# Optimization experiments

Measured on AMD Instinct MI355X. Metric: run time of the kernel, lower is better.

## Reference

```python
"""Hybrid decoder trunk: 4 interleaved layers (MLA, RWKV-7, MLA, RWKV-7), each a single SiLU-gated mixer sub-layer with a 4-head memory cross-attention head group.

Inputs:  x (BATCH, SEQ, D_MODEL) float32, mem (BATCH, 256, D_MODEL) float32,
         positions (BATCH, SEQ) int32 plus per-layer parameters.
Output:  (BATCH, SEQ, D_MODEL) float32, after the final RMSNorm.
"""
import jax
import jax.numpy as jnp
from jax import lax

D_MODEL = 1024
BATCH = 4
SEQ = 8192
DEPTH = 4

N_MEM = 256
X_HEADS = 4
X_HEAD_DIM = 128
X_WIDTH = X_HEADS * X_HEAD_DIM
MLA_HEADS = 12
QK_NOPE = 128
QK_ROPE = 64
V_HEAD = 128
Q_LORA = 384
KV_LORA = 256
ROPE_THETA = 10000.0
MIX_WIDTH = MLA_HEADS * V_HEAD
INNER = MIX_WIDTH + X_WIDTH
RWKV_HEAD = 64
RWKV_HEADS = MIX_WIDTH // RWKV_HEAD
DECAY_LORA = 64
ICLR_LORA = 64
GN_EPS = 64e-5
NORM_EPS = 1e-6
Q_BLOCK = 128
N_MIXERS = 2
N_MLA = (DEPTH + 1) // 2
N_RWKV = DEPTH // 2
MLA_IN = Q_LORA + KV_LORA + QK_ROPE + X_WIDTH + INNER
RWKV_SHIFT = 3 * MIX_WIDTH + DECAY_LORA + ICLR_LORA
RWKV_IN = RWKV_SHIFT + X_WIDTH + INNER


def split_cols(u, sizes):
    out, start = [], 0
    for n in sizes:
        out.append(u[..., start:start + n])
        start += n
    return out


def rmsnorm(x, g):
    xf = x.astype(jnp.float32)
    y = xf * lax.rsqrt(jnp.mean(xf * xf, axis=-1, keepdims=True) + NORM_EPS)
    return (y * g.astype(jnp.float32)).astype(x.dtype)


def rope_tables(positions):
    inv_freq = ROPE_THETA ** (-jnp.arange(0, QK_ROPE, 2, dtype=jnp.float32) / QK_ROPE)
    ang = positions.astype(jnp.float32)[..., None] * inv_freq
    return jnp.cos(ang), jnp.sin(ang)


def apply_rope(x, cos, sin):
    cos = cos.astype(x.dtype)
    sin = sin.astype(x.dtype)
    x1, x2 = x[..., 0::2], x[..., 1::2]
    return jnp.stack([x1 * cos - x2 * sin, x1 * sin + x2 * cos], axis=-1).reshape(x.shape)


def causal_block_attention(q_nope, q_rope, k_nope, k_rope, v):
    B, S, H, _ = q_nope.shape
    n_blocks = S // Q_BLOCK
    scale = (QK_NOPE + QK_ROPE) ** -0.5
    key_idx = jnp.arange(S)

    def to_blocks(t):
        return jnp.moveaxis(t.reshape(B, n_blocks, Q_BLOCK, *t.shape[2:]), 1, 0)

    def one_block(args):
        qn, qr, blk = args
        s = (jnp.einsum('bqhd,bkhd->bhqk', qn, k_nope)
             + jnp.einsum('bqhr,bkr->bhqk', qr, k_rope)).astype(jnp.float32) * scale
        q_idx = blk * Q_BLOCK + jnp.arange(Q_BLOCK)
        s = jnp.where(key_idx[None, :] <= q_idx[:, None], s, -jnp.inf)
        p = jax.nn.softmax(s, axis=-1).astype(v.dtype)
        return jnp.einsum('bhqk,bkhd->bqhd', p, v)

    out = lax.map(one_block, (to_blocks(q_nope), to_blocks(q_rope), jnp.arange(n_blocks)))
    return jnp.moveaxis(out, 0, 1).reshape(B, S, H * V_HEAD)


def mla_mixer(c_q, c_kv, k_rope_raw, cos, sin, q_norm_g, kv_norm_g, w_uq, w_ukv):
    B, S, _ = c_q.shape
    q = (rmsnorm(c_q, q_norm_g) @ w_uq).reshape(B, S, MLA_HEADS, QK_NOPE + QK_ROPE)
    q_nope = q[..., :QK_NOPE]
    q_rope = apply_rope(q[..., QK_NOPE:], cos[:, :, None, :], sin[:, :, None, :])
    kv = (rmsnorm(c_kv, kv_norm_g) @ w_ukv).reshape(B, S, MLA_HEADS, QK_NOPE + V_HEAD)
    k_nope, v = kv[..., :QK_NOPE], kv[..., QK_NOPE:]
    k_rope = apply_rope(k_rope_raw, cos, sin)
    return causal_block_attention(q_nope, q_rope, k_nope, k_rope, v)


def rwkv7_scan(r, w, k, v, kk, a):
    B, S, H, N = r.shape

    def step(state, inp):
        r_t, w_t, k_t, v_t, kk_t, a_t = inp
        sa = jnp.einsum('bhvk,bhk->bhv', state, -kk_t)
        state = (state * w_t[:, :, None, :]
                 + sa[..., None] * (kk_t * a_t)[:, :, None, :]
                 + v_t[..., None] * k_t[:, :, None, :])
        return state, jnp.einsum('bhvk,bhk->bhv', state, r_t)

    xs = tuple(jnp.moveaxis(t, 1, 0) for t in (r, w, k, v, kk, a))
    _, y = lax.scan(step, jnp.zeros((B, H, N, N), jnp.float32), xs)
    return jnp.moveaxis(y, 0, 1)


def rwkv7_mixer(u_shift, mu, w0, w2, a0, a2, k_k, k_a, r_k, gn_w, gn_b):
    B, S, _ = u_shift.shape
    f32 = jnp.float32
    u = u_shift.astype(f32)
    u_prev = jnp.pad(u[:, :-1], ((0, 0), (1, 0), (0, 0)))
    u = u + (u_prev - u) * mu.astype(f32)
    r, k, v, wd, ad = split_cols(u, (MIX_WIDTH, MIX_WIDTH, MIX_WIDTH, DECAY_LORA, ICLR_LORA))
    w = -jax.nn.softplus(-(w0.astype(f32) + jnp.tanh(wd) @ w2.astype(f32))) - 0.5
    decay = jnp.exp(-jnp.exp(w))
    a = jax.nn.sigmoid(a0.astype(f32) + ad @ a2.astype(f32))

    def heads(t):
        return t.reshape(B, S, RWKV_HEADS, RWKV_HEAD)

    kk = heads(k * k_k.astype(f32))
    kk = kk / jnp.maximum(jnp.linalg.norm(kk, axis=-1, keepdims=True), 1e-12)
    k = k * (1.0 + (a - 1.0) * k_a.astype(f32))
    r, decay, k, v, a = heads(r), heads(decay), heads(k), heads(v), heads(a)
    y = rwkv7_scan(r, decay, k, v, kk, a)
    mean = jnp.mean(y, axis=-1, keepdims=True)
    var = jnp.mean(jnp.square(y - mean), axis=-1, keepdims=True)
    y = (y - mean) * lax.rsqrt(var + GN_EPS)
    y = y * gn_w.astype(f32).reshape(RWKV_HEADS, RWKV_HEAD) + gn_b.astype(f32).reshape(RWKV_HEADS, RWKV_HEAD)
    bonus = jnp.sum(r * k * r_k.astype(f32).reshape(RWKV_HEADS, RWKV_HEAD), axis=-1, keepdims=True) * v
    return (y + bonus).reshape(B, S, MIX_WIDTH).astype(u_shift.dtype)


def memory_attention(q, mem_k, mem_v):
    B, S = q.shape[:2]
    s = jnp.einsum('bshd,bmhd->bhsm', q, mem_k).astype(jnp.float32) * X_HEAD_DIM ** -0.5
    p = jax.nn.softmax(s, axis=-1).astype(mem_v.dtype)
    return jnp.einsum('bhsm,bmhd->bshd', p, mem_v).reshape(B, S, X_WIDTH)


def setup_inputs(seed: int = 0) -> dict:
    key = jax.random.key(seed)
    ks = iter(jax.random.split(key, 32))

    def nrm(shape, scale):
        return scale * jax.random.normal(next(ks), shape, jnp.float32)

    def gain(shape):
        return 1.0 + nrm(shape, 0.02)

    def unif(shape, lo, hi):
        return jax.random.uniform(next(ks), shape, jnp.float32, lo, hi)

    x = nrm((BATCH, SEQ, D_MODEL), 1.0)
    mem = nrm((BATCH, N_MEM, D_MODEL), 1.0)
    offset = jax.random.randint(next(ks), (BATCH, 1), 0, 4096, dtype=jnp.int32)
    positions = (offset + jnp.arange(SEQ, dtype=jnp.int32)[None, :]).astype(jnp.int32)
    return {
        'x': x,
        'mem': mem,
        'positions': positions,
        'norm_g': gain((DEPTH, D_MODEL)),
        'mem_norm_g': gain((DEPTH, D_MODEL)),
        'w_mem_kv': nrm((DEPTH, D_MODEL, 2 * X_WIDTH), D_MODEL ** -0.5),
        'w_in_mla': nrm((N_MLA, D_MODEL, MLA_IN), D_MODEL ** -0.5),
        'mla_q_norm_g': gain((N_MLA, Q_LORA)),
        'mla_kv_norm_g': gain((N_MLA, KV_LORA)),
        'mla_w_uq': nrm((N_MLA, Q_LORA, MLA_HEADS * (QK_NOPE + QK_ROPE)), Q_LORA ** -0.5),
        'mla_w_ukv': nrm((N_MLA, KV_LORA, MLA_HEADS * (QK_NOPE + V_HEAD)), KV_LORA ** -0.5),
        'w_in_rwkv': nrm((N_RWKV, D_MODEL, RWKV_IN), D_MODEL ** -0.5),
        'rwkv_mu': unif((N_RWKV, RWKV_SHIFT), 0.0, 1.0),
        'rwkv_w0': unif((N_RWKV, MIX_WIDTH), -6.0, -1.0),
        'rwkv_w2': nrm((N_RWKV, DECAY_LORA, MIX_WIDTH), 0.1 * DECAY_LORA ** -0.5),
        'rwkv_a0': nrm((N_RWKV, MIX_WIDTH), 0.1),
        'rwkv_a2': nrm((N_RWKV, ICLR_LORA, MIX_WIDTH), 0.1 * ICLR_LORA ** -0.5),
        'rwkv_k_k': 0.85 + nrm((N_RWKV, MIX_WIDTH), 0.02),
        'rwkv_k_a': gain((N_RWKV, MIX_WIDTH)),
        'rwkv_r_k': nrm((N_RWKV, MIX_WIDTH), 0.1),
        'rwkv_gn_w': gain((N_RWKV, MIX_WIDTH)),
        'rwkv_gn_b': nrm((N_RWKV, MIX_WIDTH), 0.02),
        'w_out': nrm((DEPTH, INNER, D_MODEL), INNER ** -0.5),
        'final_g': gain((D_MODEL,)),
    }


def reference(x, mem, positions, norm_g, mem_norm_g, w_mem_kv, w_in_mla, mla_q_norm_g,
              mla_kv_norm_g, mla_w_uq, mla_w_ukv, w_in_rwkv, rwkv_mu, rwkv_w0, rwkv_w2,
              rwkv_a0, rwkv_a2, rwkv_k_k, rwkv_k_a, rwkv_r_k, rwkv_gn_w, rwkv_gn_b,
              w_out, final_g):
    B, S, _ = x.shape
    M = mem.shape[1]
    cos, sin = rope_tables(positions)
    for i in range(DEPTH):
        h = rmsnorm(x, norm_g[i])
        m = rmsnorm(mem, mem_norm_g[i])
        mem_k, mem_v = split_cols(m @ w_mem_kv[i], (X_WIDTH, X_WIDTH))
        mem_k = mem_k.reshape(B, M, X_HEADS, X_HEAD_DIM)
        mem_v = mem_v.reshape(B, M, X_HEADS, X_HEAD_DIM)
        j = i // N_MIXERS
        if i % N_MIXERS == 0:
            u = h @ w_in_mla[j]
            c_q, c_kv, k_rope_raw, q_mem, gate = split_cols(
                u, (Q_LORA, KV_LORA, QK_ROPE, X_WIDTH, INNER))
            mix = mla_mixer(c_q, c_kv, k_rope_raw, cos, sin, mla_q_norm_g[j],
                            mla_kv_norm_g[j], mla_w_uq[j], mla_w_ukv[j])
        else:
            u = h @ w_in_rwkv[j]
            u_shift, q_mem, gate = split_cols(u, (RWKV_SHIFT, X_WIDTH, INNER))
            mix = rwkv7_mixer(u_shift, rwkv_mu[j], rwkv_w0[j], rwkv_w2[j], rwkv_a0[j],
                              rwkv_a2[j], rwkv_k_k[j], rwkv_k_a[j], rwkv_r_k[j],
                              rwkv_gn_w[j], rwkv_gn_b[j])
        mem_out = memory_attention(q_mem.reshape(B, S, X_HEADS, X_HEAD_DIM), mem_k, mem_v)
        y = jnp.concatenate([mix, mem_out], axis=-1) * jax.nn.silu(gate)
        x = x + y @ w_out[i]
    return rmsnorm(x, final_g)
```

## Files before the change

kernel.hip:

```cpp
#include <hip/hip_runtime.h>
#include <hip/hip_cooperative_groups.h>
#include <cstdio>
#include <cstring>
namespace cg = cooperative_groups;

#define PROBE_MASK 0
#define EXTRA_SYNCS 0
#define HYP1 0
#define HYP2 0
#define HYP3 0
#define HYP4 0
#define HYP5 0
#define HYP6 0
#ifndef MULTI_LAUNCH
#define MULTI_LAUNCH 0
#endif

#define DI __device__ __forceinline__
typedef unsigned short u16;
typedef __attribute__((ext_vector_type(8))) short bf16x8;
typedef __attribute__((ext_vector_type(16))) float f32x16;
typedef __attribute__((ext_vector_type(2))) __bf16 bf2_t;
typedef __attribute__((ext_vector_type(2))) float f2_t;
typedef __attribute__((ext_vector_type(4))) unsigned u32x4;
// ... 71 lines not shown
DI void transpose_tile(const float* __restrict__ src, u16* __restrict__ dst, int K, int N, int tk, int tn, int drow, float* tile) {
  const int tid = otid();
  __syncthreads();
#pragma unroll
  for (int i = 0; i < 4; ++i) {
    int kr = (tid >> 4) + 16 * i, nc = (tid & 15) * 4;
    float4 v = *(const float4*)(src + (size_t)(tk * 64 + kr) * N + tn * 64 + nc);
    tile[kr * 65 + nc] = v.x; tile[kr * 65 + nc + 1] = v.y; tile[kr * 65 + nc + 2] = v.z; tile[kr * 65 + nc + 3] = v.w;
  }
  __syncthreads();
#pragma unroll
  for (int i = 0; i < 2; ++i) {
    int n = (tid >> 3) + 32 * i, kc = (tid & 7) * 8;
    float f[8];
#pragma unroll
    for (int e = 0; e < 8; ++e) f[e] = tile[(kc + e) * 65 + n];
    *(uint4*)(dst + (size_t)(drow + n) * K + tk * 64 + kc) = pack8(f);
  }
}

DI void rms_row_bf16(const float* __restrict__ src, const float* __restrict__ g, u16* __restrict__ dst, int lane) {
  float4 v[4]; float ss = 0.f;
#pragma unroll
  for (int i = 0; i < 4; ++i) { v[i] = *(const float4*)(src + i * 256 + lane * 4); ss += v[i].x * v[i].x + v[i].y * v[i].y + v[i].z * v[i].z + v[i].w * v[i].w; }
  ss = wave_sum(ss);
  float rs = rsqrtf(ss * (1.f / 1024.f) + 1e-6f);
#pragma unroll
  for (int i = 0; i < 4; ++i) {
    float4 gg = *(const float4*)(g + i * 256 + lane * 4);
    uint2 o; o.x = pack2(v[i].x * rs * gg.x, v[i].y * rs * gg.y); o.y = pack2(v[i].z * rs * gg.z, v[i].w * rs * gg.w);
    *(uint2*)(dst + i * 256 + lane * 4) = o;
  }
}

DI void phase_prep(const Params& p, char* smem) {
  const int tid = otid(), G = gridDim.x, bid = blockIdx.x;
  char* ws = p.ws;
  if (bid == 0) for (int i = tid; i < 1024; i += 256) ((int*)(ws + OFF_CNT))[i] = 0;
  float* tile = (float*)smem;
  for (int g0 = bid; g0 < 9168; g0 += G) {
    int g = g0;
    const float* src = nullptr; u16* dst = nullptr; int K = 0, N = 0; size_t dstr = 0; bool ukv = false;
    if (g < 1024) { src = p.w_mem_kv; dst = (u16*)(ws + OFF_WT_MEMKV); K = 1024; N = 1024; dstr = 1024ull * 1024; }
    else if ((g -= 1024) < 1632) { src = p.w_in_mla; dst = (u16*)(ws + OFF_WT_INMLA); K = 1024; N = 3264; dstr = 3328ull * 1024; }
    else if ((g -= 1632) < 432) { src = p.w_uq; dst = (u16*)(ws + OFF_WT_UQ); K = 384; N = 2304; dstr = 2304ull * 384; }
    else if ((g -= 432) < 384) { src = p.w_ukv; dst = (u16*)(ws + OFF_WT_UKV); K = 256; N = 3072; dstr = 3072ull * 256; ukv = true; }
    else if ((g -= 384) < 3648) { src = p.w_in_rwkv; dst = (u16*)(ws + OFF_WT_INRW); K = 1024; N = 7296; dstr = 7296ull * 1024; }
    else { g -= 3648; src = p.w_out; dst = (u16*)(ws + OFF_WT_OUT); K = 2048; N = 1024; dstr = 1024ull * 2048; }
    int ntn = N >> 6, per = (K >> 6) * ntn;
    int m = g / per, t = g - m * per;
    int tk = t / ntn, tn = t - tk * ntn;
    int drow = tn * 64;
    if (ukv) { const int hd = drow >> 8, dd = drow & 255; drow = (dd < 128) ? (hd * 128 + dd) : (1536 + hd * 128 + dd - 128); }
    transpose_tile(src + (size_t)m * K * N, dst + (size_t)m * dstr, K, N, tk, tn, drow, tile);
  }
  for (int i = bid * 256 + tid; i < 2 * 64 * 1024 / 8; i += G * 256) {
    int m = i / (64 * 1024 / 8), r = i - m * (64 * 1024 / 8);
    uint4 z; z.x = z.y = z.z = z.w = 0u;
    *(uint4*)((u16*)(ws + OFF_WT_INMLA) + (size_t)m * 3328 * 1024 + 3264ull * 1024 + (size_t)r * 8) = z;
  }
  for (int i = bid * 256 + tid; i < SHIFTW / 8; i += G * 256) { uint4 z; z.x = z.y = z.z = z.w = 0u; *(uint4*)((u16*)(ws + OFF_BND) + 4 * SHIFTW + i * 8) = z; }
  float* cs = (float*)(ws + OFF_COS); float* sn = (float*)(ws + OFF_SIN);
  for (int i = bid * 256 + tid; i < 32768 * 32; i += G * 256) {
    int tk = i >> 5, pi = i & 31;
    float inv_freq = (float)exp2(-(double)(2 * pi) / 64.0 * 13.287712379549449);
    float ang = (float)p.pos[tk] * inv_freq;
    double rev = (double)ang * 0.15915494309189535;
    float fr = (float)(rev - rint(rev));
    cs[i] = __builtin_amdgcn_cosf(fr); sn[i] = __builtin_amdgcn_sinf(fr);
  }
  const int w = tid >> 6, lane = tid & 63;
  for (int row = bid * 4 + w; row < 4096; row += G * 4) {
    int L = row >> 10, m = row & 1023;
    rms_row_bf16(p.mem + (size_t)m * 1024, p.mem_norm_g + L * 1024, (u16*)(ws + OFF_MEMH) + (size_t)row * 1024, lane);
  }
}

DI void phase_norm(const Params& p, int L, int c) {
  const int tid = otid(), w = tid >> 6, lane = tid & 63;
  const bool rw = L & 1;
  const float* xs = (L == 0) ? p.x : p.out;
  u16* H = (u16*)(p.ws + OFF_H);
  for (int lr = blockIdx.x * 4 + w; lr < TC; lr += gridDim.x * 4) {
    int gt = gtok(rw, c, lr);
    rms_row_bf16(xs + (size_t)gt * 1024, p.norm_g + L * 1024, H + (size_t)lr * 1024, lane);
  }
}

DI void phase_final_norm(const Params& p, bool dry) {
  const int tid = otid(), w = tid >> 6, lane = tid & 63;
  for (int row = blockIdx.x * 4 + w; row < 32768; row += gridDim.x * 4) {
    float* xr = p.out + (size_t)row * 1024;
    float4 v[4]; float ss = 0.f;
#pragma unroll
    for (int i = 0; i < 4; ++i) { v[i] = *(const float4*)(xr + i * 256 + lane * 4); ss += v[i].x * v[i].x + v[i].y * v[i].y + v[i].z * v[i].z + v[i].w * v[i].w; }
    ss = wave_sum(ss);
    float rs = rsqrtf(ss * (1.f / 1024.f) + 1e-6f);
#pragma unroll
    for (int i = 0; i < 4; ++i) {
      float4 gg = *(const float4*)(p.final_g + i * 256 + lane * 4);
      float4 o; o.x = v[i].x * rs * gg.x; o.y = v[i].y * rs * gg.y; o.z = v[i].z * rs * gg.z; o.w = v[i].w * rs * gg.w;
      if (!dry) *(float4*)(xr + i * 256 + lane * 4) = o;
    }
  }
}

template <int TJ, bool SWAP, int NK, class Epi>
DI void gemm_phase(const u16* __restrict__ A, size_t strideAz, int lda, const u16* __restrict__ Bt, size_t strideBz, int ldb,
                   int Z, int Mt, int Nt, int GM, int K, char* smem, const Epi& epi, int vt) {
  constexpr int BN = 64 * TJ;
  constexpr int NB = BN / 32;
  const int tid = otid(), w = tid >> 6, lane = tid & 63, r = lane & 31, h = lane >> 5;
  const int wm = w >> 1, wn = w & 1;
  u16* As = (u16*)smem;
  u16* Bs = As + 2 * 256 * 72;
  const int G = gridDim.x, per = Mt * Nt, total = Z * per;
  const int lrow = tid >> 3, lcc = (tid & 7) * 8;
  unsigned aoff[8], boff[NB];
#pragma unroll
  for (int i = 0; i < 8; ++i) aoff[i] = (unsigned)((lrow + 32 * i) * lda + lcc);
#pragma unroll
  for (int i = 0; i < NB; ++i) boff[i] = (unsigned)((lrow + 32 * i) * ldb + lcc);
  const int lds_st = lrow * 72 + lcc;
  for (int base = 0; base < total; base += G) {
    const int q = base + vt;
    if (q >= total) continue;
    const int z = q / per, qq = q - z * per;
    const int grp = qq / (GM * Nt), within = qq - grp * GM * Nt;
    const int mt = grp * GM + (within % GM), nt = within / GM;
    const u16* Ag = A + z * strideAz + (size_t)(mt * 256) * lda;
    const u16* Bg = Bt + z * strideBz + (size_t)(nt * BN) * ldb;
    u32x4 ra[2][8], rb[2][NB];
    f32x16 acc[4][TJ];
#pragma unroll
    for (int i = 0; i < 4; ++i)
#pragma unroll
      for (int j = 0; j < TJ; ++j)
#pragma unroll
        for (int e = 0; e < 16; ++e) acc[i][j][e] = 0.f;
    __syncthreads();
#pragma unroll
    for (int i = 0; i < 8; ++i) ra[0][i] = *(const u32x4*)(Ag + aoff[i]);
#pragma unroll
    for (int i = 0; i < NB; ++i) rb[0][i] = *(const u32x4*)(Bg + boff[i]);
#pragma unroll
    for (int i = 0; i < 8; ++i) ra[1][i] = *(const u32x4*)(Ag + 64 + aoff[i]);
#pragma unroll
    for (int i = 0; i < NB; ++i) rb[1][i] = *(const u32x4*)(Bg + 64 + boff[i]);
#pragma unroll
    for (int i = 0; i < 8; ++i) *(u32x4*)(As + lds_st + (32 * i) * 72) = ra[0][i];
#pragma unroll
    for (int i = 0; i < NB; ++i) *(u32x4*)(Bs + lds_st + (32 * i) * 72) = rb[0][i];
    __syncthreads();
#pragma unroll
    for (int kt = 0; kt < NK; ++kt) {
      constexpr int dummy = 0; (void)dummy;
      const int u = kt & 1;
      if (kt + 2 < NK) {
        const u16* ag = Ag + (kt + 2) * 64; const u16* bg = Bg + (kt + 2) * 64;
#pragma unroll
        for (int i = 0; i < 8; ++i) ra[u][i] = *(const u32x4*)(ag + aoff[i]);
#pragma unroll
        for (int i = 0; i < NB; ++i) rb[u][i] = *(const u32x4*)(bg + boff[i]);
      }
      const u16* as = As + u * 256 * 72 + (128 * wm + r) * 72 + 8 * h;
      const u16* bs = Bs + u * BN * 72 + (32 * TJ * wn + r) * 72 + 8 * h;
      bf16x8 af[2][4], bfr[2][TJ];
#pragma unroll
      for (int i = 0; i < 4; ++i) af[0][i] = *(const bf16x8*)(as + (32 * i) * 72);
#pragma unroll
      for (int j = 0; j < TJ; ++j) bfr[0][j] = *(const bf16x8*)(bs + (32 * j) * 72);
#pragma unroll
      for (int ks = 0; ks < 4; ++ks) {
        if (ks < 3) {
#pragma unroll
          for (int i = 0; i < 4; ++i) af[(ks + 1) & 1][i] = *(const bf16x8*)(as + (32 * i) * 72 + 16 * (ks + 1));
#pragma unroll
          for (int j = 0; j < TJ; ++j) bfr[(ks + 1) & 1][j] = *(const bf16x8*)(bs + (32 * j) * 72 + 16 * (ks + 1));
        }
        __builtin_amdgcn_sched_barrier(0);
#pragma unroll
        for (int i = 0; i < 4; ++i)
#pragma unroll
          for (int j = 0; j < TJ; ++j)
            acc[i][j] = SWAP ? MFMA32(bfr[ks & 1][j], af[ks & 1][i], acc[i][j]) : MFMA32(af[ks & 1][i], bfr[ks & 1][j], acc[i][j]);
        if (ks == 0 && kt + 1 < NK) {
          u16* ad = As + (u ^ 1) * 256 * 72 + lds_st; u16* bd = Bs + (u ^ 1) * BN * 72 + lds_st;
#pragma unroll
          for (int i = 0; i < 8; ++i) *(u32x4*)(ad + (32 * i) * 72) = ra[u ^ 1][i];
#pragma unroll
          for (int i = 0; i < NB; ++i) *(u32x4*)(bd + (32 * i) * 72) = rb[u ^ 1][i];
#pragma unroll
          for (int i = 0; i < 6; ++i) { __builtin_amdgcn_sched_group_barrier(0x008, 1, 0); __builtin_amdgcn_sched_group_barrier(0x200, 2, 0); }
        }
        __builtin_amdgcn_sched_barrier(0);
      }
      __syncthreads();
    }
#pragma unroll
    for (int i = 0; i < 4; ++i)
#pragma unroll
      for (int j = 0; j < TJ; ++j) {
        if (SWAP) epi(z, mt * 256 + 128 * wm + 32 * i + r, nt * BN + 32 * TJ * wn + 32 * j, h, acc[i][j]);
        else epi(z, mt * 256 + 128 * wm + 32 * i, nt * BN + 32 * TJ * wn + 32 * j + r, h, acc[i][j]);
      }
  }
}

struct EpiStoreBf16 {
  u16* C; int ldc; int ncols; bool dry;
  DI void operator()(int z, int row, int colbase, int h, const f32x16& a) const {
    if (dry) return;
#pragma unroll
    for (int g = 0; g < 4; ++g) {
      const int col = colbase + 8 * g + 4 * h;
      if (col < ncols) {
        u32x2 pk = {pack2(a[4 * g], a[4 * g + 1]), pack2(a[4 * g + 2], a[4 * g + 3])};
        *(u32x2*)(C + (size_t)row * ldc + col) = pk;
      }
    }
  }
};
struct EpiResid {
  const float* xin; float* xout; bool rw; int c; bool dry;
  DI void operator()(int z, int row, int colbase, int h, const f32x16& a) const {
    if (dry) return;
    const size_t o = (size_t)gtok(rw, c, row) * 1024 + colbase + 4 * h;
#pragma unroll
    for (int g = 0; g < 4; ++g) {
      float4 v = *(const float4*)(xin + o + 8 * g);
      v.x += a[4 * g]; v.y += a[4 * g + 1]; v.z += a[4 * g + 2]; v.w += a[4 * g + 3];
      *(float4*)(xout + o + 8 * g) = v;
    }
  }
};
struct EpiUQ {
  u16* Q; const float* cs; const float* sn; int c; bool dry;
  DI void operator()(int z, int row, int colbase, int h, const f32x16& a) const {
    if (dry) return;
    const int head = colbase / 192, db = colbase - head * 192;
    const int lb = row >> 13, s = row & 8191;
    u16* qp = Q + ((size_t)(lb * 12 + head) * 8192 + s) * 192 + db + 4 * h;
    const size_t ti = (size_t)(c * 16384 + row) * 32;
#pragma unroll
    for (int g = 0; g < 4; ++g) {
      float v0 = a[4 * g], v1 = a[4 * g + 1], v2 = a[4 * g + 2], v3 = a[4 * g + 3];
      if (db >= 128) {
        const int pi = (db - 128 + 8 * g + 4 * h) >> 1;
        const float2 cc = *(const float2*)(cs + ti + pi), ss = *(const float2*)(sn + ti + pi);
        const float o0 = v0 * cc.x - v1 * ss.x, o1 = v0 * ss.x + v1 * cc.x;
        const float o2 = v2 * cc.y - v3 * ss.y, o3 = v2 * ss.y + v3 * cc.y;
        v0 = o0; v1 = o1; v2 = o2; v3 = o3;
      }
      u32x2 pk = {pack2(v0, v1), pack2(v2, v3)};
      *(u32x2*)(qp + 8 * g) = pk;
    }
  }
};
struct EpiUK {
  u16* Kb; bool dry;
  DI void operator()(int z, int row, int colbase, int h, const f32x16& a) const {
    if (dry) return;
    const int head = colbase >> 7, db = colbase & 127;
    const int lb = row >> 13, s = row & 8191;
    u16* kp = Kb + ((size_t)(lb * 12 + head) * 8192 + s) * 192 + db + 4 * h;
#pragma unroll
    for (int g = 0; g < 4; ++g) {
      u32x2 pk = {pack2(a[4 * g], a[4 * g + 1]), pack2(a[4 * g + 2], a[4 * g + 3])};
      *(u32x2*)(kp + 8 * g) = pk;
    }
  }
};
struct EpiUV {
  u16* Vt; bool dry;
  DI void operator()(int z, int rowbase, int col, int h, const f32x16& a) const {
    if (dry) return;
    const int head = col >> 7, d = col & 127;
#pragma unroll
    for (int g = 0; g < 4; ++g) {
      int lr = rowbase + 8 * g + 4 * h; int lb = lr >> 13, s = lr & 8191;
      u32x2 pk = {pack2(a[4 * g], a[4 * g + 1]), pack2(a[4 * g + 2], a[4 * g + 3])};
      *(u32x2*)(Vt + (((size_t)(lb * 12 + head) * 128 + (s >> 6)) * 128 + d) * 64 + (s & 63)) = pk;
    }
  }
};
struct EpiMemKV {
  u16* MK; u16* MVt; bool dry;
  DI void operator()(int z, int rowbase, int col, int h, const f32x16& a) const {
    if (col < 512) {
      const int xh = col >> 7, d = col & 127;
#pragma unroll
      for (int e = 0; e < 16; ++e) {
        int m = rowbase + crow(e, h); int b = m >> 8, mi = m & 255;
        MK[((size_t)((z * 4 + b) * 4 + xh) * 256 + mi) * 128 + d] = f2bf(a[e]);
      }
    } else {
      const int n = col - 512, xh = n >> 7, d = n & 127;
#pragma unroll
      for (int g = 0; g < 4; ++g) {
        int m = rowbase + 8 * g + 4 * h; int b = m >> 8, mi = m & 255;
        uint2 pk; pk.x = pack2(a[4 * g], a[4 * g + 1]); pk.y = pack2(a[4 * g + 2], a[4 * g + 3]);
        *(uint2*)(MVt + (((size_t)((z * 4 + b) * 4 + xh) * 4 + (mi >> 6)) * 128 + d) * 64 + (mi & 63)) = pk;
      }
    }
  }
};

DI void phase_kvprep(const Params& p, int L, int c, bool dry) {
  const int tid = otid(), w = tid >> 6, lane = tid & 63;
  const int j = L >> 1;
  u16* U = (u16*)(p.ws + OFF_U); u16* Kb = (u16*)(p.ws + OFF_K);
  const float* cs = (const float*)(p.ws + OFF_COS); const float* sn = (const float*)(p.ws + OFF_SIN);
  for (int lr = blockIdx.x * 4 + w; lr < TC; lr += gridDim.x * 4) {
    u16* row = U + (size_t)lr * LDU_M;
    float fq[8], fk[8]; float sq = 0.f, sk = 0.f;
    if (lane < 48) { uint4 v = *(const uint4*)(row + M_CQ + lane * 8); unpack8(v, fq);
#pragma unroll
      for (int e = 0; e < 8; ++e) sq += fq[e] * fq[e]; }
    if (lane < 32) { uint4 v = *(const uint4*)(row + M_CKV + lane * 8); unpack8(v, fk);
#pragma unroll
      for (int e = 0; e < 8; ++e) sk += fk[e] * fk[e]; }
    sq = wave_sum(sq); sk = wave_sum(sk);
    float rq = rsqrtf(sq * (1.f / 384.f) + 1e-6f), rk = rsqrtf(sk * (1.f / 256.f) + 1e-6f);
    if (dry) continue;
    if (lane < 48) {
      const float* g = p.q_norm_g + j * 384 + lane * 8;
#pragma unroll
      for (int e = 0; e < 8; ++e) fq[e] = fq[e] * rq * g[e];
      *(uint4*)(row + M_CQ + lane * 8) = pack8(fq);
    }
    if (lane < 32) {
      const float* g = p.kv_norm_g + j * 256 + lane * 8;
#pragma unroll
      for (int e = 0; e < 8; ++e) fk[e] = fk[e] * rk * g[e];
      *(uint4*)(row + M_CKV + lane * 8) = pack8(fk);
    }
    if (lane < 8) {
      float f[8], o[8]; uint4 v = *(const uint4*)(row + M_KR + lane * 8); unpack8(v, f);
      int gt = c * 16384 + lr;
#pragma unroll
      for (int i = 0; i < 4; ++i) {
        float cc = cs[gt * 32 + lane * 4 + i], ss = sn[gt * 32 + lane * 4 + i];
        o[2 * i] = f[2 * i] * cc - f[2 * i + 1] * ss; o[2 * i + 1] = f[2 * i] * ss + f[2 * i + 1] * cc;
      }
      uint4 pk = pack8(o);
      int lb = lr >> 13, s = lr & 8191;
#pragma unroll
      for (int hd = 0; hd < 12; ++hd) *(uint4*)(Kb + ((size_t)(lb * 12 + hd) * 8192 + s) * 192 + 128 + lane * 8) = pk;
    }
  }
// ... 96 lines not shown
      }
      const u16* v0 = Vs + r * 72 + 8 * h;
      bf16x8 va[2][4];
#pragma unroll
      for (int dt = 0; dt < 4; ++dt) va[0][dt] = *(const bf16x8*)(v0 + (32 * dt) * 72);
      if (causal && kt * 64 + 63 > qmin) {
        const int qi = qmin + r;
#pragma unroll
        for (int e = 0; e < 16; ++e) {
          int key = kt * 64 + crow(e, h);
          if (key > qi) s0[e] = -INFINITY;
          if (key + 32 > qi) s1[e] = -INFINITY;
        }
      }
      float mx = fmaxf(s0[0], s1[0]);
#pragma unroll
      for (int e = 1; e < 16; ++e) mx = fmaxf(mx, fmaxf(s0[e], s1[e]));
      mx = fmaxf(mx, __shfl_xor(mx, 32));
      if (__builtin_amdgcn_ballot_w64((mx - m) * c > 8.f) != 0ull) {
        const float mn = fmaxf(m, mx);
        const float alpha = ex2((m - mn) * c);
        m = mn;
        l *= alpha;
#pragma unroll
        for (int dt = 0; dt < 4; ++dt)
#pragma unroll
          for (int e = 0; e < 16; ++e) o[dt][e] *= alpha;
      }
      const float mc = m * c;
      float ps = 0.f;
#pragma unroll
      for (int e = 0; e < 16; ++e) { s0[e] = ex2(fmaf(s0[e], c, -mc)); s1[e] = ex2(fmaf(s1[e], c, -mc)); ps += s0[e] + s1[e]; }
      l += ps;
      bf16x8 pf[4];
      {
        u32x4 t;
        t.x = pack2(s0[0], s0[1]); t.y = pack2(s0[2], s0[3]); t.z = pack2(s0[4], s0[5]); t.w = pack2(s0[6], s0[7]); pf[0] = __builtin_bit_cast(bf16x8, t);
        t.x = pack2(s0[8], s0[9]); t.y = pack2(s0[10], s0[11]); t.z = pack2(s0[12], s0[13]); t.w = pack2(s0[14], s0[15]); pf[1] = __builtin_bit_cast(bf16x8, t);
        t.x = pack2(s1[0], s1[1]); t.y = pack2(s1[2], s1[3]); t.z = pack2(s1[4], s1[5]); t.w = pack2(s1[6], s1[7]); pf[2] = __builtin_bit_cast(bf16x8, t);
        t.x = pack2(s1[8], s1[9]); t.y = pack2(s1[10], s1[11]); t.z = pack2(s1[12], s1[13]); t.w = pack2(s1[14], s1[15]); pf[3] = __builtin_bit_cast(bf16x8, t);
      }
#pragma unroll
      for (int kk = 0; kk < 4; ++kk) {
        if (kk < 3) {
#pragma unroll
          for (int dt = 0; dt < 4; ++dt) va[(kk + 1) & 1][dt] = *(const bf16x8*)(v0 + (32 * dt) * 72 + 16 * (kk + 1));
        }
        __builtin_amdgcn_sched_barrier(0);
#pragma unroll
        for (int dt = 0; dt < 4; ++dt) o[dt] = MFMA32(va[kk & 1][dt], pf[kk], o[dt]);
        __builtin_amdgcn_sched_barrier(0);
      }
    }
    __syncthreads();
  }
  const float lt = l + __shfl_xor(l, 32);
  const float inv = 1.f / lt;
  if (dry) return;
  u16* yrow = Yp + (size_t)(32 * w + r) * ldy;
#pragma unroll
  for (int dt = 0; dt < 4; ++dt)
#pragma unroll
    for (int g = 0; g < 4; ++g) {
      const int d = 32 * dt + 8 * g + 4 * h;
      uint2 gv = *(const uint2*)(yrow + d);
      float g0 = bf2f(gv.x & 0xffffu), g1 = bf2f(gv.x >> 16), g2 = bf2f(gv.y & 0xffffu), g3 = bf2f(gv.y >> 16);
      uint2 ov;
      ov.x = pack2(o[dt][4 * g] * inv * silu(g0), o[dt][4 * g + 1] * inv * silu(g1));
      ov.y = pack2(o[dt][4 * g + 2] * inv * silu(g2), o[dt][4 * g + 3] * inv * silu(g3));
      *(uint2*)(yrow + d) = ov;
    }
}

template <int DQK>
DI void attn_item_c(const u16* __restrict__ Qp, int ldq, const u16* __restrict__ Kp, const u16* __restrict__ Vtp, int ldv,
                    int nkt, int q0, float c, u16* Yp, int ldy, char* smem, bool dry) {
  constexpr int KLD = DQK + 8;
  constexpr int NKC = DQK * 64 / 8 / 256;
  constexpr int NKS = DQK / 16;
  constexpr int CPR = DQK / 8;
  constexpr int BUFE = 64 * KLD + 128 * 72;
  u16* L0 = (u16*)smem;
  const int tid = otid(), w = tid >> 6, lane = tid & 63, r = lane & 31, h = lane >> 5;
  bf16x8 qf[NKS];
  {
    const u16* qrow = Qp + (size_t)(32 * w + r) * ldq + 8 * h;
#pragma unroll
    for (int ks = 0; ks < NKS; ++ks) qf[ks] = *(const bf16x8*)(qrow + 16 * ks);
  }
  f32x16 o[4];
#pragma unroll
  for (int dt = 0; dt < 4; ++dt)
#pragma unroll
    for (int e = 0; e < 16; ++e) o[dt][e] = 0.f;
  float m = -INFINITY, l = 0.f;
  u32x4 kstA[NKC], vstA[4], kstB[NKC], vstB[4];
  const int vd = tid >> 3, vc8 = tid & 7;
  int kso[NKC];
#pragma unroll
  for (int i = 0; i < NKC; ++i) { int id = tid + 256 * i; int row = id / CPR, cc = id - row * CPR; kso[i] = row * KLD + cc * 8; }
  const int vso = 64 * KLD + vd * 72 + 16 * (vc8 >> 1) + 4 * (vc8 & 1);
  const int nktp = (nkt + 3) & ~3;
  auto gload = [&](u32x4* ks_, u32x4* vs_, int j) {
    const u16* kg = Kp + (size_t)(j + 1) * 64 * DQK;
#pragma unroll
    for (int i = 0; i < NKC; ++i) ks_[i] = *(const u32x4*)(kg + (size_t)(tid + 256 * i) * 8);
#pragma unroll
    for (int i = 0; i < 4; ++i) vs_[i] = *(const u32x4*)(Vtp + (size_t)j * 8192 + (size_t)(tid + 256 * i) * 8);
  };
  auto lstore = [&](const u32x4* ks_, const u32x4* vs_, u16* Lb) {
#pragma unroll
    for (int i = 0; i < NKC; ++i) *(u32x4*)(Lb + kso[i]) = ks_[i];
#pragma unroll
    for (int i = 0; i < 4; ++i) {
      u16* dst = Lb + vso + (32 * i) * 72;
      u32x2 lo = {vs_[i].x, vs_[i].y}, hi = {vs_[i].z, vs_[i].w};
      *(u32x2*)dst = lo; *(u32x2*)(dst + 8) = hi;
    }
  };
  __syncthreads();
  gload(kstA, vstA, 0);
  gload(kstB, vstB, 1);
  f32x16 sa0, sa1, sb0, sb1;
#pragma unroll
  for (int e = 0; e < 16; ++e) { sa0[e] = 0.f; sa1[e] = 0.f; }
  {
    const u16* kr = Kp + (size_t)r * DQK + 8 * h;
#pragma unroll
    for (int ks = 0; ks < NKS; ++ks) {
      bf16x8 a0 = *(const bf16x8*)(kr + 16 * ks), a1 = *(const bf16x8*)(kr + 32 * DQK + 16 * ks);
      sa0 = MFMA32(a0, qf[ks], sa0); sa1 = MFMA32(a1, qf[ks], sa1);
    }
  }
  lstore(kstA, vstA, L0);
  gload(kstA, vstA, 2);
  __syncthreads();
  const int qmin = q0 + 32 * w;
  const int qi = qmin + r;
  auto body = [&](int kt, u32x4* wk, u32x4* wv, f32x16& s0, f32x16& s1, f32x16& n0, f32x16& n1) {
    const u16* Ks = L0 + (kt & 1) * BUFE;
    const u16* Vs = Ks + 64 * KLD;
    u16* Ln = L0 + ((kt + 1) & 1) * BUFE;
    const bool active = !(kt * 64 > qmin + 31);
    if (kt * 64 + 63 > qmin) {
#pragma unroll
      for (int e = 0; e < 16; ++e) {
        int key = kt * 64 + crow(e, h);
        if (key > qi) s0[e] = -INFINITY;
        if (key + 32 > qi) s1[e] = -INFINITY;
      }
    }
    float mx = fmaxf(s0[0], s1[0]);
#pragma unroll
    for (int e = 1; e < 16; ++e) mx = fmaxf(mx, fmaxf(s0[e], s1[e]));
    mx = fmaxf(mx, __shfl_xor(mx, 32));
    if (__builtin_amdgcn_ballot_w64((mx - m) * c > 8.f) != 0ull) {
      const float mn = fmaxf(m, mx);
      const float alpha = ex2((m - mn) * c);
      m = mn;
      l *= alpha;
#pragma unroll
      for (int dt = 0; dt < 4; ++dt)
#pragma unroll
        for (int e = 0; e < 16; ++e) o[dt][e] *= alpha;
    }
    const float mc = m * c;
#pragma unroll
    for (int e = 0; e < 16; ++e) { n0[e] = 0.f; n1[e] = 0.f; }
    const u16* k0 = Ks + r * KLD + 8 * h;
    bf16x8 ka[2][2];
    ka[0][0] = *(const bf16x8*)(k0); ka[0][1] = *(const bf16x8*)(k0 + 32 * KLD);
    bf16x8 pf[4];
    u32x4 pk[4];
    float ps = 0.f;
#pragma unroll
    for (int ks = 0; ks < NKS; ++ks) {
      if (ks + 1 < NKS) {
        ka[(ks + 1) & 1][0] = *(const bf16x8*)(k0 + 16 * (ks + 1));
        ka[(ks + 1) & 1][1] = *(const bf16x8*)(k0 + 32 * KLD + 16 * (ks + 1));
      }
      __builtin_amdgcn_sched_barrier(0);
      n0 = MFMA32(ka[ks & 1][0], qf[ks], n0); n1 = MFMA32(ka[ks & 1][1], qf[ks], n1);
      if (ks < 8) {
#pragma unroll
        for (int e4 = 0; e4 < 4; ++e4) {
          const int e = (4 * ks + e4) & 15;
          if (ks < 4) { s0[e] = ex2(fmaf(s0[e], c, -mc)); ps += s0[e]; }
          else        { s1[e] = ex2(fmaf(s1[e], c, -mc)); ps += s1[e]; }
        }
      }
      if (ks == 1) {
        lstore(wk, wv, Ln);
        gload(wk, wv, kt + 3);
      }
      if (ks == 4)  { pk[0].x = pack2(s0[0], s0[1]);  pk[0].y = pack2(s0[2], s0[3]);   pk[0].z = pack2(s0[4], s0[5]);   pk[0].w = pack2(s0[6], s0[7]); }
      if (ks == 5)  { pk[1].x = pack2(s0[8], s0[9]);  pk[1].y = pack2(s0[10], s0[11]); pk[1].z = pack2(s0[12], s0[13]); pk[1].w = pack2(s0[14], s0[15]); }
      if (ks == 8)  { pk[2].x = pack2(s1[0], s1[1]);  pk[2].y = pack2(s1[2], s1[3]);   pk[2].z = pack2(s1[4], s1[5]);   pk[2].w = pack2(s1[6], s1[7]); }
      if (ks == 9)  { pk[3].x = pack2(s1[8], s1[9]);  pk[3].y = pack2(s1[10], s1[11]); pk[3].z = pack2(s1[12], s1[13]); pk[3].w = pack2(s1[14], s1[15]); }
      __builtin_amdgcn_sched_barrier(0);
    }
    l += ps;
#pragma unroll
    for (int i = 0; i < 4; ++i) pf[i] = __builtin_bit_cast(bf16x8, pk[i]);
    if (active) {
      const u16* v0 = Vs + r * 72 + 8 * h;
      bf16x8 va[2][4];
#pragma unroll
      for (int dt = 0; dt < 4; ++dt) va[0][dt] = *(const bf16x8*)(v0 + (32 * dt) * 72);
#pragma unroll
      for (int kk = 0; kk < 4; ++kk) {
        if (kk < 3) {
#pragma unroll
          for (int dt = 0; dt < 4; ++dt) va[(kk + 1) & 1][dt] = *(const bf16x8*)(v0 + (32 * dt) * 72 + 16 * (kk + 1));
        }
        __builtin_amdgcn_sched_barrier(0);
#pragma unroll
        for (int dt = 0; dt < 4; ++dt) o[dt] = MFMA32(va[kk & 1][dt], pf[kk], o[dt]);
        __builtin_amdgcn_sched_barrier(0);
      }
    }
    __syncthreads();
  };
  for (int kt4 = 0; kt4 < nktp; kt4 += 4) {
    body(kt4 + 0, kstB, vstB, sa0, sa1, sb0, sb1); body(kt4 + 1, kstA, vstA, sb0, sb1, sa0, sa1);
    body(kt4 + 2, kstB, vstB, sa0, sa1, sb0, sb1); body(kt4 + 3, kstA, vstA, sb0, sb1, sa0, sa1);
  }
  const float lt = l + __shfl_xor(l, 32);
  const float inv = 1.f / lt;
  if (dry) return;
  u16* yrow = Yp + (size_t)(32 * w + r) * ldy;
#pragma unroll
  for (int dt = 0; dt < 4; ++dt)
#pragma unroll
    for (int g = 0; g < 4; ++g) {
      const int d = 32 * dt + 8 * g + 4 * h;
      uint2 gv = *(const uint2*)(yrow + d);
      float g0 = bf2f(gv.x & 0xffffu), g1 = bf2f(gv.x >> 16), g2 = bf2f(gv.y & 0xffffu), g3 = bf2f(gv.y >> 16);
      uint2 ov;
      ov.x = pack2(o[dt][4 * g] * inv * silu(g0), o[dt][4 * g + 1] * inv * silu(g1));
      ov.y = pack2(o[dt][4 * g + 2] * inv * silu(g2), o[dt][4 * g + 3] * inv * silu(g3));
      *(uint2*)(yrow + d) = ov;
    }
}

DI void memattn_item(const Params& p, int L, int c, int item, char* smem, bool dry) {
  const bool rw = L & 1;
  const int ldu = rw ? LDU_R : LDU_M, oq = rw ? R_QM : M_QM, og = rw ? R_GATE : M_GATE;
  const int tile = item >> 2, xh = item & 3;
  const int b = gtok(rw, c, tile * 128) >> 13;
  u16* U = (u16*)(p.ws + OFF_U);
  const u16* MK = (const u16*)(p.ws + OFF_MEMK) + (size_t)((L * 4 + b) * 4 + xh) * 256 * 128;
  const u16* MV = (const u16*)(p.ws + OFF_MEMVT) + (size_t)((L * 4 + b) * 4 + xh) * 128 * 256;
  attn_item<128>(U + (size_t)tile * 128 * ldu + oq + xh * 128, ldu, MK, MV, 256, 4, 0, false,
                 0.08838834764831845f * 1.4426950408889634f, U + (size_t)tile * 128 * ldu + og + 1536 + xh * 128, ldu, smem, dry);
}

DI void phase_attn(const Params& p, int L, int c, char* smem, int* s_item, bool dry) {
  int* cnt = (int*)(p.ws + OFF_CNT) + 64 + ((L * 2 + c) * 2 + (dry ? 1 : 0)) * 16;
  u16* U = (u16*)(p.ws + OFF_U);
  const u16* Q = (const u16*)(p.ws + OFF_Q); const u16* Kb = (const u16*)(p.ws + OFF_K); const u16* Vt = (const u16*)(p.ws + OFF_VT);
  const int xcc = (int)(__builtin_amdgcn_s_getreg((3 << 11) | 20) & 7u);
  for (int k = 0; k < 8; ++k) {
    const int x = (xcc + k) & 7;
    for (;;) {
      __syncthreads();
      if (otid() == 0) *s_item = atomicAdd(cnt + x, 1);
      __syncthreads();
      const int item = *s_item;
      if (item >= 192) break;
      const int qt = 63 - (item & 63), bh = 3 * x + (item >> 6);
      const int lb = bh / 12, head = bh - lb * 12;
      const int q0 = qt * 128;
      attn_item_c<192>(Q + ((size_t)(lb * 12 + head) * 8192 + q0) * 192, 192, Kb + (size_t)(lb * 12 + head) * 8192 * 192,
                     Vt + (size_t)(lb * 12 + head) * 128 * 8192, 8192, 2 * (qt + 1), q0,
                     0.07216878364870323f * 1.4426950408889634f,
                     U + (size_t)(lb * 8192 + q0) * LDU_M + M_GATE + head * 128, LDU_M, smem, dry);
    }
  }
  for (;;) {
    __syncthreads();
    if (otid() == 0) *s_item = atomicAdd(cnt + 8, 1);
    __syncthreads();
    const int item = *s_item;
    if (item >= 512) break;
    memattn_item(p, L, c, item, smem, dry);
  }
}

DI void scan_item(const Params& p, int L, int c, int item, char* smem, bool dry) {
  const int tid = otid(), w = tid >> 6, lane = tid & 63, r = lane & 31, h = lane >> 5;
  const int j = L >> 1;
  const int b = item / 48, rem = item - b * 48, head = rem >> 1, half = rem & 1;
  float* PAb  = (float*)smem;
  float* Vstb = PAb + 2 * 10240;
  float* Ystb = Vstb + 3 * 1024;
  float* PRM  = Ystb + 2 * 1024;
  float* BONb = PRM + 10 * 64;
  u16* A1  = (u16*)(BONb + 96);
  u16* W2t = A1 + 2 * 32 * 72;
  float* LO  = (float*)(W2t + 2 * 64 * 72);
  const u16* U = (const u16*)(p.ws + OFF_U);
  const u16* BND = (const u16*)(p.ws + OFF_BND);
  u16* YR = (u16*)(p.ws + OFF_YR); u16* BV = (u16*)(p.ws + OFF_BV);
  float* ST = (float*)(p.ws + OFF_ST);
  float* STATE = (float*)(p.ws + OFF_STATE);
  __syncthreads();
  if (tid < 64) {
    const float* mu = p.mu + j * SHIFTW;
    const int hc = head * 64 + tid;
    PRM[0 * 64 + tid] = mu[R_R + hc]; PRM[1 * 64 + tid] = mu[R_K + hc]; PRM[2 * 64 + tid] = mu[R_WD + tid]; PRM[3 * 64 + tid] = mu[R_AD + tid];
    PRM[4 * 64 + tid] = p.w0[j * 1536 + hc]; PRM[5 * 64 + tid] = p.a0[j * 1536 + hc]; PRM[6 * 64 + tid] = p.k_k[j * 1536 + hc];
    PRM[7 * 64 + tid] = p.k_a[j * 1536 + hc]; PRM[8 * 64 + tid] = p.r_k[j * 1536 + hc];
    PRM[9 * 64 + tid] = (tid < 32) ? mu[R_V + head * 64 + 32 * half + tid] : 0.f;
  }
  for (int e = tid; e < 8192; e += 256) {
    int arr = e >> 12, jj = (e >> 6) & 63, cc = e & 63;
    const float* src = (arr ? p.a2 : p.w2) + (size_t)j * 64 * 1536;
    W2t[(arr * 64 + cc) * 72 + jj] = f2bf(src[jj * 1536 + head * 64 + cc]);
  }
  const int rowl = lane >> 3, ks = lane & 7, row32 = 8 * w + rowl;
  float S[8];
  {
    float* sp = STATE + ((size_t)((b * 24 + head) * 64 + 32 * half + row32)) * 64 + 8 * ks;
#pragma unroll
    for (int i = 0; i < 8; ++i) S[i] = (c == 0) ? 0.f : sp[i];
  }
  const int tt = tid >> 3, cs = tid & 7, c4 = cs & 3;
  uint4 Rr_c, Rr_p, Rk_c, Rk_p, Rw_c, Rw_p, Ra_c, Ra_p, Rv_c, Rv_p;
  const uint4 zero4 = {0u, 0u, 0u, 0u};
  auto load_raw = [&](int tc) {
    const int lr = b * 4096 + tc * 32 + tt;
    const int s = c * 4096 + tc * 32 + tt;
    const u16* cur = U + (size_t)lr * LDU_R;
    const u16* prv = (s == 0) ? (BND + (size_t)4 * SHIFTW) : ((s == 4096 && c == 1) ? (BND + (size_t)b * SHIFTW) : (cur - LDU_R));
    Rr_c = *(const uint4*)(cur + R_R + head * 64 + cs * 8);  Rr_p = *(const uint4*)(prv + R_R + head * 64 + cs * 8);
    Rk_c = *(const uint4*)(cur + R_K + head * 64 + cs * 8);  Rk_p = *(const uint4*)(prv + R_K + head * 64 + cs * 8);
    Rw_c = *(const uint4*)(cur + R_WD + cs * 8);             Rw_p = *(const uint4*)(prv + R_WD + cs * 8);
    Ra_c = *(const uint4*)(cur + R_AD + cs * 8);             Ra_p = *(const uint4*)(prv + R_AD + cs * 8);
    const int vo = R_V + head * 64 + 32 * half + c4 * 8;
    Rv_c = *(const uint4*)(cur + vo);                        Rv_p = *(const uint4*)(prv + vo);
  };
  uint4 d_y = zero4, d_v = zero4; float d_sm = 0.f, d_sq = 0.f; int d_lr = -1;
  auto flush_out = [&]() {
    if (cs < 4 && !dry && d_lr >= 0) {
      const size_t o = (size_t)d_lr * 1536 + head * 64 + 32 * half + cs * 8;
      *(uint4*)(YR + o) = d_y;
      *(uint4*)(BV + o) = d_v;
      if (cs == 0) {
        float* stp = ST + ((size_t)(d_lr * 24 + head) * 2 + half) * 2;
        stp[0] = d_sm; stp[1] = d_sq;
      }
    }
  };
  float rm[8], km[8];
  auto prep1 = [&](float* Vst) {
    float cu[8], pv[8], t8[8];
    unpack8(Rr_c, cu); unpack8(Rr_p, pv);
#pragma unroll
    for (int e = 0; e < 8; ++e) rm[e] = cu[e] + (pv[e] - cu[e]) * PRM[0 * 64 + cs * 8 + e];
    unpack8(Rk_c, cu); unpack8(Rk_p, pv);
#pragma unroll
    for (int e = 0; e < 8; ++e) km[e] = cu[e] + (pv[e] - cu[e]) * PRM[1 * 64 + cs * 8 + e];
    unpack8(Rw_c, cu); unpack8(Rw_p, pv);
#pragma unroll
    for (int e = 0; e < 8; ++e) {
      float xw = cu[e] + (pv[e] - cu[e]) * PRM[2 * 64 + cs * 8 + e];
      float ee = ex2(xw * 2.8853900817779268f);
      t8[e] = 1.f - 2.f * frcp(ee + 1.f);
    }
    *(uint4*)(A1 + (0 * 32 + tt) * 72 + cs * 8) = pack8(t8);
    unpack8(Ra_c, cu); unpack8(Ra_p, pv);
#pragma unroll
// ... 350 lines not shown
```

Before: 12.21 ms.

## Reschedule GEMM and attention pipelines to overlap loads with MFMA work

In the GEMM main loop, the global prefetch for tile kt+2 moves into the first MFMA step, interleaved with matrix ops, and the LDS store moves to the second step. The fragment loads for the next tile are issued during the last k-step, and the block barrier moves earlier to step 2. In the attention kernel, the exp2 work is spread evenly across all K sub-steps, and the K/V LDS store and global load move into the PV MFMA loop. The goal is better latency hiding of memory traffic behind MFMA, but the moved barrier and buffer reuse raise hazard risk and register pressure.

```diff
diff --git a/kernel.hip b/kernel.hip
--- a/kernel.hip
+++ b/kernel.hip
@@ -247,24 +247,19 @@
 #pragma unroll
     for (int i = 0; i < NB; ++i) *(u32x4*)(Bs + lds_st + (32 * i) * 72) = rb[0][i];
     __syncthreads();
+    bf16x8 af[2][4], bfr[2][TJ];
 #pragma unroll
     for (int kt = 0; kt < NK; ++kt) {
       constexpr int dummy = 0; (void)dummy;
       const int u = kt & 1;
-      if (kt + 2 < NK) {
-        const u16* ag = Ag + (kt + 2) * 64; const u16* bg = Bg + (kt + 2) * 64;
-#pragma unroll
-        for (int i = 0; i < 8; ++i) ra[u][i] = *(const u32x4*)(ag + aoff[i]);
-#pragma unroll
-        for (int i = 0; i < NB; ++i) rb[u][i] = *(const u32x4*)(bg + boff[i]);
-      }
       const u16* as = As + u * 256 * 72 + (128 * wm + r) * 72 + 8 * h;
       const u16* bs = Bs + u * BN * 72 + (32 * TJ * wn + r) * 72 + 8 * h;
-      bf16x8 af[2][4], bfr[2][TJ];
-#pragma unroll
-      for (int i = 0; i < 4; ++i) af[0][i] = *(const bf16x8*)(as + (32 * i) * 72);
-#pragma unroll
-      for (int j = 0; j < TJ; ++j) bfr[0][j] = *(const bf16x8*)(bs + (32 * j) * 72);
+      if (kt == 0) {
+#pragma unroll
+        for (int i = 0; i < 4; ++i) af[0][i] = *(const bf16x8*)(as + (32 * i) * 72);
+#pragma unroll
+        for (int j = 0; j < TJ; ++j) bfr[0][j] = *(const bf16x8*)(bs + (32 * j) * 72);
+      }
 #pragma unroll
       for (int ks = 0; ks < 4; ++ks) {
         if (ks < 3) {
@@ -272,6 +267,13 @@
           for (int i = 0; i < 4; ++i) af[(ks + 1) & 1][i] = *(const bf16x8*)(as + (32 * i) * 72 + 16 * (ks + 1));
 #pragma unroll
           for (int j = 0; j < TJ; ++j) bfr[(ks + 1) & 1][j] = *(const bf16x8*)(bs + (32 * j) * 72 + 16 * (ks + 1));
+        } else if (kt + 1 < NK) {
+          const u16* asn = As + (u ^ 1) * 256 * 72 + (128 * wm + r) * 72 + 8 * h;
+          const u16* bsn = Bs + (u ^ 1) * BN * 72 + (32 * TJ * wn + r) * 72 + 8 * h;
+#pragma unroll
+          for (int i = 0; i < 4; ++i) af[0][i] = *(const bf16x8*)(asn + (32 * i) * 72);
+#pragma unroll
+          for (int j = 0; j < TJ; ++j) bfr[0][j] = *(const bf16x8*)(bsn + (32 * j) * 72);
         }
         __builtin_amdgcn_sched_barrier(0);
 #pragma unroll
@@ -279,7 +281,16 @@
 #pragma unroll
           for (int j = 0; j < TJ; ++j)
             acc[i][j] = SWAP ? MFMA32(bfr[ks & 1][j], af[ks & 1][i], acc[i][j]) : MFMA32(af[ks & 1][i], bfr[ks & 1][j], acc[i][j]);
-        if (ks == 0 && kt + 1 < NK) {
+        if (ks == 0 && kt + 2 < NK) {
+          const u16* ag = Ag + (kt + 2) * 64; const u16* bg = Bg + (kt + 2) * 64;
+#pragma unroll
+          for (int i = 0; i < 8; ++i) ra[u][i] = *(const u32x4*)(ag + aoff[i]);
+#pragma unroll
+          for (int i = 0; i < NB; ++i) rb[u][i] = *(const u32x4*)(bg + boff[i]);
+#pragma unroll
+          for (int i = 0; i < 6; ++i) { __builtin_amdgcn_sched_group_barrier(0x008, 1, 0); __builtin_amdgcn_sched_group_barrier(0x020, 2, 0); }
+        }
+        if (ks == 1 && kt + 1 < NK) {
           u16* ad = As + (u ^ 1) * 256 * 72 + lds_st; u16* bd = Bs + (u ^ 1) * BN * 72 + lds_st;
 #pragma unroll
           for (int i = 0; i < 8; ++i) *(u32x4*)(ad + (32 * i) * 72) = ra[u ^ 1][i];
@@ -289,8 +300,8 @@
           for (int i = 0; i < 6; ++i) { __builtin_amdgcn_sched_group_barrier(0x008, 1, 0); __builtin_amdgcn_sched_group_barrier(0x200, 2, 0); }
         }
         __builtin_amdgcn_sched_barrier(0);
-      }
-      __syncthreads();
+        if (ks == 2) __syncthreads();
+      }
     }
 #pragma unroll
     for (int i = 0; i < 4; ++i)
@@ -693,7 +704,7 @@
     }
     float mx = fmaxf(s0[0], s1[0]);
 #pragma unroll
-    for (int e = 1; e < 16; ++e) mx = fmaxf(mx, fmaxf(s0[e], s1[e]));
+    for (int e = 1; e < 16; ++e) mx = fmaxf(fmaxf(mx, s0[e]), s1[e]);
     mx = fmaxf(mx, __shfl_xor(mx, 32));
     if (__builtin_amdgcn_ballot_w64((mx - m) * c > 8.f) != 0ull) {
       const float mn = fmaxf(m, mx);
@@ -722,22 +733,22 @@
       }
       __builtin_amdgcn_sched_barrier(0);
       n0 = MFMA32(ka[ks & 1][0], qf[ks], n0); n1 = MFMA32(ka[ks & 1][1], qf[ks], n1);
-      if (ks < 8) {
-#pragma unroll
-        for (int e4 = 0; e4 < 4; ++e4) {
-          const int e = (4 * ks + e4) & 15;
-          if (ks < 4) { s0[e] = ex2(fmaf(s0[e], c, -mc)); ps += s0[e]; }
-          else        { s1[e] = ex2(fmaf(s1[e], c, -mc)); ps += s1[e]; }
+      {
+        constexpr int dummy0 = 0; (void)dummy0;
+        const int e_lo = (32 * ks) / NKS, e_hi = (32 * (ks + 1)) / NKS;
+#pragma unroll
+        for (int q = 0; q < 3; ++q) {
+          const int e = e_lo + q;
+          if (e < e_hi) {
+            if (e < 16) { s0[e & 15] = ex2(fmaf(s0[e & 15], c, -mc)); ps += s0[e & 15]; }
+            else        { s1[e & 15] = ex2(fmaf(s1[e & 15], c, -mc)); ps += s1[e & 15]; }
+          }
         }
       }
-      if (ks == 1) {
-        lstore(wk, wv, Ln);
-        gload(wk, wv, kt + 3);
-      }
-      if (ks == 4)  { pk[0].x = pack2(s0[0], s0[1]);  pk[0].y = pack2(s0[2], s0[3]);   pk[0].z = pack2(s0[4], s0[5]);   pk[0].w = pack2(s0[6], s0[7]); }
-      if (ks == 5)  { pk[1].x = pack2(s0[8], s0[9]);  pk[1].y = pack2(s0[10], s0[11]); pk[1].z = pack2(s0[12], s0[13]); pk[1].w = pack2(s0[14], s0[15]); }
-      if (ks == 8)  { pk[2].x = pack2(s1[0], s1[1]);  pk[2].y = pack2(s1[2], s1[3]);   pk[2].z = pack2(s1[4], s1[5]);   pk[2].w = pack2(s1[6], s1[7]); }
-      if (ks == 9)  { pk[3].x = pack2(s1[8], s1[9]);  pk[3].y = pack2(s1[10], s1[11]); pk[3].z = pack2(s1[12], s1[13]); pk[3].w = pack2(s1[14], s1[15]); }
+      if (ks == 3)  { pk[0].x = pack2(s0[0], s0[1]);  pk[0].y = pack2(s0[2], s0[3]);   pk[0].z = pack2(s0[4], s0[5]);   pk[0].w = pack2(s0[6], s0[7]); }
+      if (ks == 6)  { pk[1].x = pack2(s0[8], s0[9]);  pk[1].y = pack2(s0[10], s0[11]); pk[1].z = pack2(s0[12], s0[13]); pk[1].w = pack2(s0[14], s0[15]); }
+      if (ks == 9)  { pk[2].x = pack2(s1[0], s1[1]);  pk[2].y = pack2(s1[2], s1[3]);   pk[2].z = pack2(s1[4], s1[5]);   pk[2].w = pack2(s1[6], s1[7]); }
+      if (ks == NKS - 1) { pk[3].x = pack2(s1[8], s1[9]);  pk[3].y = pack2(s1[10], s1[11]); pk[3].z = pack2(s1[12], s1[13]); pk[3].w = pack2(s1[14], s1[15]); }
       __builtin_amdgcn_sched_barrier(0);
     }
     l += ps;
@@ -757,8 +768,13 @@
         __builtin_amdgcn_sched_barrier(0);
 #pragma unroll
         for (int dt = 0; dt < 4; ++dt) o[dt] = MFMA32(va[kk & 1][dt], pf[kk], o[dt]);
+        if (kk == 0) lstore(wk, wv, Ln);
+        if (kk == 1) gload(wk, wv, kt + 3);
         __builtin_amdgcn_sched_barrier(0);
       }
+    } else {
+      lstore(wk, wv, Ln);
+      gload(wk, wv, kt + 3);
     }
     __syncthreads();
   };
```

Result: faster. 11.95 ms (-2.1%).
